# Optimization experiments

Hardware: AMD Instinct MI355X
Metric: run time of the kernel (lower is better)

## Reference

```python
"""Hybrid autoregressive decoder trunk, DEPTH layers with parallel head groups (Hymba-style).

Each layer: RMSNorm -> one combined input projection whose columns are partitioned among
  (A) differential attention (4 heads, ALiBi, causal, swept in 128-query blocks),
  (B) sliding-window GQA (window 128) with learned per-head sinks and ALiBi, banded blocks,
  (C) RWKV-7 time mixing (token shift, data-dependent decay, generalized delta-rule state),
-> per-group outputs concatenated (512 + 512 + 1024 = D_MODEL) -> one output projection -> residual add;
then RMSNorm -> SwiGLU FFN -> residual add. One final RMSNorm.
Input x: (BATCH, SEQ, D_MODEL) float32. Output: (BATCH, SEQ, D_MODEL).
"""
import math
import jax, jax.numpy as jnp
from jax import lax
import numpy as np

D_MODEL = 2048
BATCH = 1
SEQ = 8192
DEPTH = 4

DIFF_HEADS = 4
DIFF_QK_DIM = 64
DIFF_V_DIM = 2 * DIFF_QK_DIM
DIFF_WIDTH = DIFF_HEADS * DIFF_V_DIM
DIFF_QK_COLS = DIFF_HEADS * 2 * DIFF_QK_DIM
SWA_Q_HEADS = 8
SWA_KV_HEADS = 2
SWA_GROUP = SWA_Q_HEADS // SWA_KV_HEADS
SWA_HEAD_DIM = 64
SWA_WINDOW = 128
SWA_WIDTH = SWA_Q_HEADS * SWA_HEAD_DIM
SWA_KV_COLS = SWA_KV_HEADS * SWA_HEAD_DIM
RWKV_HEADS = 16
RWKV_HEAD_DIM = 64
RWKV_WIDTH = RWKV_HEADS * RWKV_HEAD_DIM
DECAY_LORA = 96
ICLR_LORA = 96
GATE_LORA = 256
RWKV_COLS = 3 * RWKV_WIDTH + DECAY_LORA + ICLR_LORA + GATE_LORA

MIX_WIDTH = DIFF_WIDTH + SWA_WIDTH + RWKV_WIDTH
IN_COLS = 2 * DIFF_QK_COLS + DIFF_WIDTH + SWA_WIDTH + 2 * SWA_KV_COLS + RWKV_COLS
FFN_HIDDEN = (8 * D_MODEL + 3 * 256 - 1) // (3 * 256) * 256

ALIBI_HEADS = DIFF_HEADS + SWA_Q_HEADS
Q_BLOCK = 128
NORM_EPS = 1e-5
RWKV_GN_EPS = 64e-5
NEG_INF = -1e30


def _split(z, sizes):
    out, start = [], 0
    for s in sizes:
        out.append(z[..., start:start + s])
        start += s
    return out


def rms_norm(x, g):
    xf = x.astype(jnp.float32)
    y = xf * lax.rsqrt(jnp.mean(xf * xf, axis=-1, keepdims=True) + NORM_EPS)
    return (y * g.astype(jnp.float32)).astype(x.dtype)


def alibi_slopes():
    idx = jnp.arange(1, ALIBI_HEADS + 1, dtype=jnp.float32)
    m = jnp.exp2(-8.0 * idx / ALIBI_HEADS)
    diff_idx = np.arange(2, ALIBI_HEADS, 3)
    swa_idx = np.setdiff1d(np.arange(ALIBI_HEADS), diff_idx)
    return m[diff_idx], m[swa_idx]


def token_shift(h, mu):
    prev = jnp.pad(h, ((0, 0), (1, 0), (0, 0)))[:, :-1]
    return h + (prev - h) * mu


def diff_attention(q, k, v, lam, lambda_init, subln_g, slopes):
    b, t = q.shape[:2]
    nblk = t // Q_BLOCK
    qf = q.astype(jnp.float32) * (DIFF_QK_DIM ** -0.5)
    kf = k.astype(jnp.float32)
    vf = v.astype(jnp.float32)
    q_blocks = jnp.moveaxis(qf.reshape(b, nblk, Q_BLOCK, DIFF_HEADS, 2, DIFF_QK_DIM), 1, 0)
    kpos = jnp.arange(t)

    def one_block(args):
        q_blk, blk = args
        s = jnp.einsum('bqhcd,bkhcd->bhcqk', q_blk, kf)
        qpos = blk * Q_BLOCK + jnp.arange(Q_BLOCK)
        dist = qpos[:, None] - kpos[None, :]
        s = s - slopes[None, :, None, None, None] * dist.astype(jnp.float32)
        s = jnp.where(dist >= 0, s, NEG_INF)
        p = jax.nn.softmax(s, axis=-1)
        w = p[:, :, 0] - lam * p[:, :, 1]
        return jnp.einsum('bhqk,bkhe->bqhe', w, vf)

    o = lax.map(one_block, (q_blocks, jnp.arange(nblk)))
    o = jnp.moveaxis(o, 0, 1).reshape(b, t, DIFF_HEADS, DIFF_V_DIM)
    o = o * lax.rsqrt(jnp.mean(o * o, axis=-1, keepdims=True) + NORM_EPS)
    o = o * subln_g.astype(jnp.float32) * (1.0 - lambda_init)
    return o.reshape(b, t, DIFF_WIDTH)


def sliding_window_attention(q, k, v, sinks, slopes):
    b, t = q.shape[:2]
    W = SWA_WINDOW
    nb = t // W
    qb = (q.astype(jnp.float32) * (SWA_HEAD_DIM ** -0.5)).reshape(
        b, nb, W, SWA_KV_HEADS, SWA_GROUP, SWA_HEAD_DIM)

    def band(z):
        zb = z.astype(jnp.float32).reshape(b, nb, W, SWA_KV_HEADS, SWA_HEAD_DIM)
        prev = jnp.pad(zb, ((0, 0), (1, 0), (0, 0), (0, 0), (0, 0)))[:, :-1]
        return jnp.concatenate([prev, zb], axis=2)

    kw, vw = band(k), band(v)
    s = jnp.einsum('bnqhgd,bnkhd->bnhgqk', qb, kw)
    i = jnp.arange(W)
    j = jnp.arange(2 * W)
    dist = i[:, None] + W - j[None, :]
    key_abs = jnp.arange(nb)[:, None, None] * W - W + j[None, None, :]
    valid = (dist >= 0) & (dist < W) & (key_abs >= 0)
    bias = -slopes.reshape(SWA_KV_HEADS, SWA_GROUP)[:, :, None, None] * dist.astype(jnp.float32)
    s = jnp.where(valid[None, :, None, None], s + bias, NEG_INF)
    sink = jnp.broadcast_to(
        sinks.astype(jnp.float32).reshape(SWA_KV_HEADS, SWA_GROUP)[None, None, :, :, None, None],
        s.shape[:-1] + (1,))
    p = jax.nn.softmax(jnp.concatenate([s, sink], axis=-1), axis=-1)[..., :-1]
    o = jnp.einsum('bnhgqk,bnkhd->bnqhgd', p, vw)
    return o.reshape(b, t, SWA_WIDTH)


def wkv7_scan(r, w, k, v, a, bvec):
    b, t, H, N = r.shape

    def step(S, inp):
        r_t, w_t, k_t, v_t, a_t, b_t = inp
        sa = jnp.einsum('bhvk,bhk->bhv', S, a_t)
        S = S * w_t[:, :, None, :] + sa[..., None] * b_t[:, :, None, :] + v_t[..., None] * k_t[:, :, None, :]
        return S, jnp.einsum('bhvk,bhk->bhv', S, r_t)

    xs = tuple(jnp.moveaxis(z, 1, 0) for z in (r, w, k, v, a, bvec))
    S0 = jnp.zeros((b, H, N, N), jnp.float32)
    _, y = lax.scan(step, S0, xs)
    return jnp.moveaxis(y, 0, 1)


def rwkv7_time_mix(feats, w0, w2, a0, a2, g2, k_k, k_a, r_k, ln_w, ln_b):
    b, t = feats.shape[:2]
    H, N = RWKV_HEADS, RWKV_HEAD_DIM
    f32 = jnp.float32
    r, k, v, wl, al, gl = _split(feats.astype(f32),
                                 [RWKV_WIDTH] * 3 + [DECAY_LORA, ICLR_LORA, GATE_LORA])
    logw = -jax.nn.softplus(-(w0.astype(f32) + jnp.tanh(wl) @ w2.astype(f32))) - 0.5
    decay = jnp.exp(-jnp.exp(logw))
    a = jax.nn.sigmoid(a0.astype(f32) + al @ a2.astype(f32))
    g = jax.nn.sigmoid(gl) @ g2.astype(f32)

    def hs(z):
        return z.reshape(b, t, H, N)

    kk = hs(k * k_k.astype(f32))
    kk = kk / jnp.maximum(jnp.sqrt(jnp.sum(kk * kk, axis=-1, keepdims=True)), 1e-12)
    k = k * (1.0 + (a - 1.0) * k_a.astype(f32))
    r4, k4, v4, a4 = hs(r), hs(k), hs(v), hs(a)
    y = wkv7_scan(r4, hs(decay), k4, v4, -kk, kk * a4)
    mu = jnp.mean(y, axis=-1, keepdims=True)
    var = jnp.mean(jnp.square(y - mu), axis=-1, keepdims=True)
    y = ((y - mu) * lax.rsqrt(var + RWKV_GN_EPS)).reshape(b, t, RWKV_WIDTH)
    y = y * ln_w.astype(f32) + ln_b.astype(f32)
    bonus = jnp.sum(r4 * k4 * r_k.astype(f32), axis=-1, keepdims=True) * v4
    y = y + bonus.reshape(b, t, RWKV_WIDTH)
    return y * g


def setup_inputs(seed: int = 0) -> dict:
    key = jax.random.key(seed)
    ks = jax.random.split(key, 22)
    f32 = jnp.float32
    L = DEPTH

    def nrm(k, shape, scale):
        return jax.random.normal(k, shape, f32) * scale

    return {
        'x': nrm(ks[0], (BATCH, SEQ, D_MODEL), 1.0),
        'attn_norm_g': 1.0 + nrm(ks[1], (L, D_MODEL), 0.02),
        'w_in': nrm(ks[2], (L, D_MODEL, IN_COLS), D_MODEL ** -0.5),
        'diff_lambda': nrm(ks[3], (L, 4, DIFF_QK_DIM), 0.1),
        'diff_subln_g': 1.0 + nrm(ks[4], (L, DIFF_V_DIM), 0.02),
        'swa_sinks': nrm(ks[5], (L, SWA_Q_HEADS), 0.5),
        'rwkv_mu': jax.random.uniform(ks[6], (L, RWKV_COLS), f32),
        'rwkv_w0': jax.random.uniform(ks[7], (L, RWKV_WIDTH), f32, minval=-5.0, maxval=0.0),
        'rwkv_w2': nrm(ks[8], (L, DECAY_LORA, RWKV_WIDTH), 0.3 * DECAY_LORA ** -0.5),
        'rwkv_a0': nrm(ks[9], (L, RWKV_WIDTH), 0.2),
        'rwkv_a2': nrm(ks[10], (L, ICLR_LORA, RWKV_WIDTH), 0.3 * ICLR_LORA ** -0.5),
        'rwkv_g2': nrm(ks[11], (L, GATE_LORA, RWKV_WIDTH), GATE_LORA ** -0.5),
        'rwkv_k_k': 0.85 + nrm(ks[12], (L, RWKV_WIDTH), 0.02),
        'rwkv_k_a': 1.0 + nrm(ks[13], (L, RWKV_WIDTH), 0.02),
        'rwkv_r_k': nrm(ks[14], (L, RWKV_HEADS, RWKV_HEAD_DIM), 0.1),
        'rwkv_ln_w': 1.0 + nrm(ks[15], (L, RWKV_WIDTH), 0.02),
        'rwkv_ln_b': nrm(ks[16], (L, RWKV_WIDTH), 0.02),
        'w_out': nrm(ks[17], (L, MIX_WIDTH, D_MODEL), MIX_WIDTH ** -0.5),
        'ffn_norm_g': 1.0 + nrm(ks[18], (L, D_MODEL), 0.02),
        'w_gate_up': nrm(ks[19], (L, D_MODEL, 2 * FFN_HIDDEN), D_MODEL ** -0.5),
        'w_down': nrm(ks[20], (L, FFN_HIDDEN, D_MODEL), FFN_HIDDEN ** -0.5),
        'final_norm_g': 1.0 + nrm(ks[21], (D_MODEL,), 0.02),
    }


def reference(x, attn_norm_g, w_in, diff_lambda, diff_subln_g, swa_sinks, rwkv_mu,
              rwkv_w0, rwkv_w2, rwkv_a0, rwkv_a2, rwkv_g2, rwkv_k_k, rwkv_k_a, rwkv_r_k,
              rwkv_ln_w, rwkv_ln_b, w_out, ffn_norm_g, w_gate_up, w_down, final_norm_g):
    b, t, _ = x.shape
    diff_slopes, swa_slopes = alibi_slopes()
    for l in range(DEPTH):
        h = rms_norm(x, attn_norm_g[l])
        proj = h @ w_in[l]
        qa, ka, va, qb, kb, vb, rw = _split(
            proj, [DIFF_QK_COLS, DIFF_QK_COLS, DIFF_WIDTH, SWA_WIDTH, SWA_KV_COLS, SWA_KV_COLS, RWKV_COLS])

        lambda_init = 0.8 - 0.6 * math.exp(-0.3 * l)
        lamv = diff_lambda[l].astype(jnp.float32)
        lam = jnp.exp(jnp.sum(lamv[0] * lamv[1])) - jnp.exp(jnp.sum(lamv[2] * lamv[3])) + lambda_init
        ya = diff_attention(qa.reshape(b, t, DIFF_HEADS, 2, DIFF_QK_DIM),
                            ka.reshape(b, t, DIFF_HEADS, 2, DIFF_QK_DIM),
                            va.reshape(b, t, DIFF_HEADS, DIFF_V_DIM),
                            lam, lambda_init, diff_subln_g[l], diff_slopes)

        yb = sliding_window_attention(qb.reshape(b, t, SWA_Q_HEADS, SWA_HEAD_DIM),
                                      kb.reshape(b, t, SWA_KV_HEADS, SWA_HEAD_DIM),
                                      vb.reshape(b, t, SWA_KV_HEADS, SWA_HEAD_DIM),
                                      swa_sinks[l], swa_slopes)

        feats = token_shift(rw, rwkv_mu[l])
        yc = rwkv7_time_mix(feats, rwkv_w0[l], rwkv_w2[l], rwkv_a0[l], rwkv_a2[l], rwkv_g2[l],
                            rwkv_k_k[l], rwkv_k_a[l], rwkv_r_k[l], rwkv_ln_w[l], rwkv_ln_b[l])

        mix = jnp.concatenate([ya.astype(x.dtype), yb.astype(x.dtype), yc.astype(x.dtype)], axis=-1)
        x = x + mix @ w_out[l]

        h = rms_norm(x, ffn_norm_g[l])
        gate, up = _split(h @ w_gate_up[l], [FFN_HIDDEN, FFN_HIDDEN])
        x = x + (jax.nn.silu(gate) * up) @ w_down[l]
    return rms_norm(x, final_norm_g)
```

## Files before the change

kernel.hip:

```cpp
#include <hip/hip_runtime.h>
#include <hip/hip_cooperative_groups.h>
#include <cstdio>
#include <cstdint>
namespace cg = cooperative_groups;

#define LAS __attribute__((address_space(3)))
typedef unsigned short bf16_t;
typedef short bf16x8 __attribute__((ext_vector_type(8)));
typedef float f32x4 __attribute__((ext_vector_type(4)));
typedef float f32x2 __attribute__((ext_vector_type(2)));
typedef float f32x16 __attribute__((ext_vector_type(16)));
typedef unsigned u32x4 __attribute__((ext_vector_type(4)));
typedef unsigned u32x2 __attribute__((ext_vector_type(2)));
typedef __bf16 bf16x2_t __attribute__((ext_vector_type(2)));

constexpr int M = 8192, DM = 2048, INC = 5824, INCP = 5888, FF = 5632, GU = 11264, RW0 = 2304, RWC = 3520;
constexpr int NL = 4, NCH = 64, CL = 128;
constexpr float EPS = 1e-5f, LOG2E = 1.4426950408889634f;
constexpr float QSC = 0.125f * LOG2E;

constexpr size_t MiB = 1u << 20;
constexpr size_t SZ_WIN = (size_t)INCP * DM * 2, SZ_WOUT = (size_t)DM * DM * 2, SZ_WGU = (size_t)GU * DM * 2, SZ_WDN = (size_t)DM * FF * 2;
constexpr size_t SZ_W2T = 1024 * 128 * 2, SZ_G2T = 1024 * 256 * 2;
constexpr size_t LW_WIN = 0, LW_WOUT = LW_WIN + SZ_WIN, LW_WGU = LW_WOUT + SZ_WOUT, LW_WDN = LW_WGU + SZ_WGU, LW_W2T = LW_WDN + SZ_WDN,
// ... 362 lines not shown
#pragma unroll
            for (int w2 = 1; w2 < 8; ++w2) m = fmaxf(m, kr[w2 * 8 + lane]);
            ((float*)(p->ws + WS_KNP))[(size_t)(gw >> 3) * 8 + lane] = m; }
        __syncthreads(); }
}

__device__ __forceinline__ void phase_prep2(KP p, int l, int gw, int NGW, int lane) {
    const float* KR = (const float*)(p->ws + WS_KR); const float* A = (const float*)(p->ws + WS_A);
    float* KF = (float*)(p->ws + WS_KF); float* AN = (float*)(p->ws + WS_AN); float* BB = (float*)(p->ws + WS_BB);
    const float* k_k = p->in[12] + l * 1024; const float* k_a = p->in[13] + l * 1024;
    const int c0 = 16 * lane;
    for (int t = gw; t < M; t += NGW) { const size_t o = (size_t)t * 1024 + c0; float n2 = 0.f; f32x4 kkv[4], kr[4], av[4];
#pragma unroll
        for (int q = 0; q < 4; ++q) { kr[q] = *(const f32x4*)(KR + o + 4 * q); av[q] = *(const f32x4*)(A + o + 4 * q); kkv[q] = kr[q] * *(const f32x4*)(k_k + c0 + 4 * q);
            n2 += (kkv[q][0] * kkv[q][0] + kkv[q][1] * kkv[q][1]) + (kkv[q][2] * kkv[q][2] + kkv[q][3] * kkv[q][3]); }
        n2 = quad_sum(n2); const float inv = 1.0f / fmaxf(sqrtf(n2), 1e-12f);
#pragma unroll
        for (int q = 0; q < 4; ++q) { const f32x4 kk = kkv[q] * inv; const f32x4 ka = *(const f32x4*)(k_a + c0 + 4 * q);
            *(f32x4*)(KF + o + 4 * q) = kr[q] * (1.0f + (av[q] - 1.0f) * ka); *(f32x4*)(AN + o + 4 * q) = -kk; *(f32x4*)(BB + o + 4 * q) = kk * av[q]; }
    }
}

template <int MODE>
__device__ __forceinline__ void scan_task(KP p, int l, LAS unsigned char* wl, int c, int h, int lane) {
    constexpr int NPV = MODE == 0 ? 1 : (MODE == 1 ? 2 : 3);
    constexpr int SB = 4;
    LAS float* vec = (LAS float*)wl;
    LAS float* ybuf = (LAS float*)(wl + 7 * SB * 256);
    const float* DECp = (const float*)(p->ws + WS_DEC); const float* Ap = (const float*)(p->ws + WS_A); const bf16_t* PROJ = (const bf16_t*)(p->ws + WS_PROJ);
    const int rb = lane >> 2, cb = lane & 3, t0 = c * CL;
    f32x2 s[4][8];
    if (MODE == 0) {
#pragma unroll
        for (int r = 0; r < 4; ++r)
#pragma unroll
            for (int q = 0; q < 8; ++q) { s[r][q].x = (4 * rb + r == 16 * cb + 2 * q) ? 1.f : 0.f; s[r][q].y = (4 * rb + r == 16 * cb + 2 * q + 1) ? 1.f : 0.f; }
    } else if (MODE == 1) {
#pragma unroll
        for (int r = 0; r < 4; ++r)
#pragma unroll
            for (int q = 0; q < 8; ++q) s[r][q] = (f32x2){0.f, 0.f};
    } else {
        const float* SI = (const float*)(p->ws + WS_SI) + ((size_t)(h * NCH + c)) * 4096;
#pragma unroll
        for (int x = 0; x < 16; ++x) { const f32x4 v = *(const f32x4*)(SI + (16 * cb + x) * 64 + 4 * rb);
#pragma unroll
            for (int r = 0; r < 4; ++r) { if (x & 1) s[r][x >> 1].y = v[r]; else s[r][x >> 1].x = v[r]; } }
    }
    const int lst = lane >> 4, lq = lane & 15;
    const f32x4 kk4 = *(const f32x4*)(p->in[12] + l * 1024 + 64 * h + 4 * lq), ka4 = *(const f32x4*)(p->in[13] + l * 1024 + 64 * h + 4 * lq);
    f32x4 lnw4 = (f32x4){0.f, 0.f, 0.f, 0.f}, lnb4 = lnw4, rk4 = lnw4;
    if (MODE == 2) { lnw4 = *(const f32x4*)(p->in[15] + l * 1024 + 64 * h + 4 * lq); lnb4 = *(const f32x4*)(p->in[16] + l * 1024 + 64 * h + 4 * lq); rk4 = *(const f32x4*)(p->in[14] + l * 1024 + 64 * h + 4 * lq); }
    const size_t goff = (size_t)(t0 + lst) * 1024 + 64 * h + 4 * lq;
    const int pvo[3] = {1024, 2048, 0};
    f32x4 mu4[NPV];
#pragma unroll
    for (int v = 0; v < NPV; ++v) mu4[v] = *(const f32x4*)(p->in[6] + (size_t)l * RWC + pvo[v] + 64 * h + 4 * lq);
    const bf16_t* pj = PROJ + (size_t)(t0 + lst) * INCP + RW0 + 64 * h + 4 * lq;
    const float* Gp = (const float*)(p->ws + WS_G);
    struct Pre { f32x4 dec, a, g; u32x2 cur[NPV], prv[NPV]; };
    Pre pA, pB;
#define SCAN_LOAD(P_, SBI) do { if ((SBI) < CL / SB) { const size_t ro = (size_t)(SB * (SBI)); P_.dec = *(const f32x4*)(DECp + goff + ro * 1024); P_.a = *(const f32x4*)(Ap + goff + ro * 1024); \
        if constexpr (MODE == 2) P_.g = *(const f32x4*)(Gp + goff + ro * 1024); \
        const bool first = (t0 + (int)ro + lst) == 0; \
        _Pragma("unroll") for (int v = 0; v < NPV; ++v) { P_.cur[v] = *(const u32x2*)(pj + ro * INCP + pvo[v]); P_.prv[v] = first ? (u32x2){0u, 0u} : *(const u32x2*)(pj + ro * INCP + pvo[v] - INCP); } } } while (0)
#define SCAN_SHIFT(P_, V) ({ const f32x4 c_ = (f32x4){bflo(P_.cur[V].x), bfhi(P_.cur[V].x), bflo(P_.cur[V].y), bfhi(P_.cur[V].y)}, q_ = (f32x4){bflo(P_.prv[V].x), bfhi(P_.prv[V].x), bflo(P_.prv[V].y), bfhi(P_.prv[V].y)}; c_ + (q_ - c_) * mu4[V]; })
#define SCAN_STAGE(P_) do { const f32x4 kr = SCAN_SHIFT(P_, 0), av = P_.a; const f32x4 kkv = kr * kk4; \
        float n2 = (kkv[0] * kkv[0] + kkv[1] * kkv[1]) + (kkv[2] * kkv[2] + kkv[3] * kkv[3]); n2 = row16_sum(n2); \
        const float inv = __builtin_amdgcn_rsqf(fmaxf(n2, 1e-24f)); const f32x4 kkn = kkv * inv; \
        LAS float* vw = vec + lst * 64 + 4 * lq; \
        *(LAS f32x4*)(vw + 0 * SB * 64) = P_.dec; *(LAS f32x4*)(vw + 1 * SB * 64) = -kkn; *(LAS f32x4*)(vw + 2 * SB * 64) = kkn * av; \
        if constexpr (MODE != 0) { *(LAS f32x4*)(vw + 3 * SB * 64) = kr * (1.0f + (av - 1.0f) * ka4); *(LAS f32x4*)(vw + 4 * SB * 64) = SCAN_SHIFT(P_, 1); } \
        if constexpr (MODE == 2) { *(LAS f32x4*)(vw + 5 * SB * 64) = SCAN_SHIFT(P_, 2); *(LAS f32x4*)(vw + 6 * SB * 64) = P_.g; } } while (0)
    SCAN_LOAD(pA, 0); SCAN_LOAD(pB, 1);
    for (int sb = 0; sb < CL / SB; ++sb) {
        if (sb & 1) { SCAN_STAGE(pB); SCAN_LOAD(pB, sb + 2); } else { SCAN_STAGE(pA); SCAN_LOAD(pA, sb + 2); }
#pragma unroll 1
        for (int st = 0; st < SB; ++st) {
            const LAS float* vb = vec + st * 64 + 16 * cb;
            float sa[4];
            {   f32x2 a2[8];
#pragma unroll
                for (int q = 0; q < 4; ++q) { const f32x4 y = *(const LAS f32x4*)(vb + 1 * SB * 64 + 4 * q); a2[2 * q] = (f32x2){y[0], y[1]}; a2[2 * q + 1] = (f32x2){y[2], y[3]}; }
#pragma unroll
                for (int r = 0; r < 4; ++r) { f32x2 a = s[r][0] * a2[0];
#pragma unroll
                    for (int q = 1; q < 8; ++q) a = s[r][q] * a2[q] + a;
                    sa[r] = quad_sum(a.x + a.y); } }
            f32x4 vv = (f32x4){0.f, 0.f, 0.f, 0.f};
            if (MODE != 0) vv = *(const LAS f32x4*)(vec + (4 * SB + st) * 64 + 4 * rb);
#pragma unroll
            for (int q = 0; q < 4; ++q) { const f32x4 w4 = *(const LAS f32x4*)(vb + 0 * SB * 64 + 4 * q), b4 = *(const LAS f32x4*)(vb + 2 * SB * 64 + 4 * q);
                const f32x2 w0 = (f32x2){w4[0], w4[1]}, w1 = (f32x2){w4[2], w4[3]}, b0 = (f32x2){b4[0], b4[1]}, b1 = (f32x2){b4[2], b4[3]};
                if (MODE == 0) {
#pragma unroll
                    for (int r = 0; r < 4; ++r) { s[r][2 * q] = s[r][2 * q] * w0 + b0 * sa[r]; s[r][2 * q + 1] = s[r][2 * q + 1] * w1 + b1 * sa[r]; }
                } else { const f32x4 k4 = *(const LAS f32x4*)(vb + 3 * SB * 64 + 4 * q); const f32x2 k0 = (f32x2){k4[0], k4[1]}, k1 = (f32x2){k4[2], k4[3]};
#pragma unroll
                    for (int r = 0; r < 4; ++r) { s[r][2 * q] = s[r][2 * q] * w0 + (b0 * sa[r] + k0 * vv[r]); s[r][2 * q + 1] = s[r][2 * q + 1] * w1 + (b1 * sa[r] + k1 * vv[r]); }
                } }
            if (MODE == 2) {
                f32x2 r2[8];
#pragma unroll
                for (int q = 0; q < 4; ++q) { const f32x4 x = *(const LAS f32x4*)(vb + 5 * SB * 64 + 4 * q); r2[2 * q] = (f32x2){x[0], x[1]}; r2[2 * q + 1] = (f32x2){x[2], x[3]}; }
                f32x4 yv;
#pragma unroll
                for (int r = 0; r < 4; ++r) { f32x2 a = s[r][0] * r2[0];
#pragma unroll
                    for (int q = 1; q < 8; ++q) a = s[r][q] * r2[q] + a;
                    yv[r] = quad_sum(a.x + a.y); }
                if (cb == 0) *(LAS f32x4*)(ybuf + st * 64 + 4 * rb) = yv;
            }
        }
        if (MODE == 2) {
            bf16_t* MIX = (bf16_t*)(p->ws + WS_MIX);
            const int t = t0 + SB * sb + lst; const LAS float* vr = vec + lst * 64 + 4 * lq;
            const f32x4 y = *(const LAS f32x4*)(ybuf + lst * 64 + 4 * lq), rr = *(const LAS f32x4*)(vr + 5 * SB * 64), kk = *(const LAS f32x4*)(vr + 3 * SB * 64),
                        vv = *(const LAS f32x4*)(vr + 4 * SB * 64), g = *(const LAS f32x4*)(vr + 6 * SB * 64);
            const float mean = row16_sum((y[0] + y[1]) + (y[2] + y[3])) * (1.0f / 64.0f);
            const f32x4 d = y - mean;
            const float var = row16_sum((d[0] * d[0] + d[1] * d[1]) + (d[2] * d[2] + d[3] * d[3])) * (1.0f / 64.0f);
            const f32x4 rkk = rr * kk * rk4;
            const float bon = row16_sum((rkk[0] + rkk[1]) + (rkk[2] + rkk[3]));
            const f32x4 o = (d * __builtin_amdgcn_rsqf(var + 64e-5f) * lnw4 + lnb4 + vv * bon) * g;
            u32x2 wv; wv.x = cvtpk(o[0], o[1]); wv.y = cvtpk(o[2], o[3]);
            *(u32x2*)(MIX + (size_t)t * DM + 1024 + 64 * h + 4 * lq) = wv;
        }
    }
    if (MODE == 0) { float* dst = (float*)(p->ws + WS_PB) + ((size_t)(h * NCH + c)) * 4096;
#pragma unroll
        for (int r = 0; r < 4; ++r)
#pragma unroll
            for (int q = 0; q < 4; ++q) *(f32x4*)(dst + (4 * rb + r) * 64 + 16 * cb + 4 * q) = (f32x4){s[r][2 * q].x, s[r][2 * q].y, s[r][2 * q + 1].x, s[r][2 * q + 1].y}; }
    if (MODE == 1) { float* dst = (float*)(p->ws + WS_UB) + ((size_t)(h * NCH + c)) * 4096;
#pragma unroll
        for (int x = 0; x < 16; ++x) { f32x4 v;
#pragma unroll
            for (int r = 0; r < 4; ++r) v[r] = (x & 1) ? s[r][x >> 1].y : s[r][x >> 1].x;
            *(f32x4*)(dst + (16 * cb + x) * 64 + 4 * rb) = v; } }
}

#undef SCAN_LOAD
#undef SCAN_SHIFT
#undef SCAN_STAGE
__device__ __forceinline__ void s2_head(KP p, LAS unsigned char* lds, int h, const int tid) {
    const float* PB = (const float*)(p->ws + WS_PB) + (size_t)h * NCH * 4096; const float* UT = (const float*)(p->ws + WS_UB) + (size_t)h * NCH * 4096;
    float* SI = (float*)(p->ws + WS_SI) + (size_t)h * NCH * 4096;
    const int lane = tid & 63, w = __builtin_amdgcn_readfirstlane(tid >> 6), n = lane & 31, lh = lane >> 5, to = (w >> 1) & 1, ti = w & 1;
    static_assert((NCH - 1) % 3 == 0, "three rotating prefetch buffers");
    if (w >= 4) {
        for (int c = 0; c < NCH - 1; ++c) __syncthreads();
    } else {
        f32x16 sreg, ua, ub, uc2; float pa[32], pb[32], pc2[32];
#pragma unroll
        for (int r = 0; r < 16; ++r) sreg[r] = 0.f;
        const int offu = (32 * to + 4 * lh) * 64 + 32 * ti + n, offp = (4 * lh) * 64 + 32 * to + n;
#define S2_LOAD(CH, U_, P_) do { const int ch_ = (CH) < NCH - 1 ? (CH) : NCH - 2; const float* pb_ = PB + (size_t)ch_ * 4096 + offp; const float* ub_ = UT + (size_t)ch_ * 4096 + offu; \
        _Pragma("unroll") for (int r = 0; r < 16; ++r) { const int cr = ((r & 3) + 8 * (r >> 2)) * 64; U_[r] = ub_[cr]; P_[r] = pb_[cr]; P_[16 + r] = pb_[2048 + cr]; } } while (0)
#define S2_STEP(C, UC_, PC_, UN_, PN_) do { \
        {   float* si = SI + (size_t)(C) * 4096 + offu; \
            _Pragma("unroll") for (int r = 0; r < 16; ++r) si[((r & 3) + 8 * (r >> 2)) * 64] = sreg[r]; } \
        LAS f32x4* ex = (LAS f32x4*)(lds + ((C) & 1) * 16384); \
        _Pragma("unroll") for (int q = 0; q < 4; ++q) ex[(w * 4 + q) * 64 + lane] = (f32x4){sreg[4 * q], sreg[4 * q + 1], sreg[4 * q + 2], sreg[4 * q + 3]}; \
        __syncthreads(); \
        S2_LOAD((C) + 2, UN_, PN_); \
        f32x16 preg; \
        _Pragma("unroll") for (int q = 0; q < 4; ++q) { const f32x4 v = ex[((w ^ 2) * 4 + q) * 64 + lane]; preg[4 * q] = v[0]; preg[4 * q + 1] = v[1]; preg[4 * q + 2] = v[2]; preg[4 * q + 3] = v[3]; } \
        f32x16 acc = UC_; \
        if (to == 0) { \
            _Pragma("unroll") for (int r = 0; r < 16; ++r) acc = __builtin_amdgcn_mfma_f32_32x32x2f32(PC_[r], sreg[r], acc, 0, 0, 0); \
            _Pragma("unroll") for (int r = 0; r < 16; ++r) acc = __builtin_amdgcn_mfma_f32_32x32x2f32(PC_[16 + r], preg[r], acc, 0, 0, 0); \
        } else { \
            _Pragma("unroll") for (int r = 0; r < 16; ++r) acc = __builtin_amdgcn_mfma_f32_32x32x2f32(PC_[r], preg[r], acc, 0, 0, 0); \
            _Pragma("unroll") for (int r = 0; r < 16; ++r) acc = __builtin_amdgcn_mfma_f32_32x32x2f32(PC_[16 + r], sreg[r], acc, 0, 0, 0); } \
        sreg = acc; } while (0)
        S2_LOAD(0, ua, pa); S2_LOAD(1, ub, pb);
#pragma unroll 1
        for (int c = 0; c < NCH - 1; c += 3) {
            S2_STEP(c, ua, pa, uc2, pc2);
            S2_STEP(c + 1, ub, pb, ua, pa);
            S2_STEP(c + 2, uc2, pc2, ub, pb);
        }
        {   float* si = SI + (size_t)(NCH - 1) * 4096 + offu;
#pragma unroll
            for (int r = 0; r < 16; ++r) si[((r & 3) + 8 * (r >> 2)) * 64] = sreg[r]; }
#undef S2_LOAD
#undef S2_STEP
    }
    __syncthreads();
}

template <int DV, bool SWA>
__device__ __forceinline__ void attn_unit(LAS unsigned char* lds, const bf16_t* Q, const bf16_t* Kp, const bf16_t* VT, float slope2, int q0, float sink2,
                                          float* Of32, float* MLp, bf16_t* Obf, const int tid, int kt_lo, int kt_hi, float kn) {
    constexpr int KROW = 144, KTILE = 64 * KROW, VTILE = DV * KROW, BUF = KTILE + VTILE, NVL = DV / 64;
    const int lane = tid & 63, w = __builtin_amdgcn_readfirstlane(tid >> 6), r32 = lane & 31, hi = lane >> 5;
    const int qpos = q0 + 32 * w + r32;
    bf16x8 qf[4];
#pragma unroll
    for (int j = 0; j < 4; ++j) qf[j] = *(const bf16x8*)(Q + (size_t)qpos * INCP + 16 * j + 8 * hi);
    int kt0 = kt_lo, kt1 = kt_hi;
    if (!SWA) {
        float qq = 0.f, qk = 0.f;
#pragma unroll
        for (int j = 0; j < 4; ++j) { const bf16x8 kf = *(const bf16x8*)(Kp + (size_t)qpos * INCP + 16 * j + 8 * hi);
#pragma unroll
            for (int e = 0; e < 8; ++e) { const float qv = bf2f((unsigned short)qf[j][e]), kv = bf2f((unsigned short)kf[e]); qq += qv * qv; qk += qv * kv; } }
        qq = xor32_sum(qq); qk = xor32_sum(qk);
        const float dneed = (sqrtf(qq) * kn - qk + 45.0f) / slope2;
        float kneed = (float)qpos - dneed;
        kneed = fminf(kneed, dppm<0xB1>(kneed)); kneed = fminf(kneed, dppm<0x4E>(kneed)); kneed = fminf(kneed, dppm<0x141>(kneed)); kneed = fminf(kneed, dppm<0x140>(kneed));
        LAS float* red = (LAS float*)(lds + 2 * BUF);
        if ((lane & 15) == 0) red[w * 4 + (lane >> 4)] = kneed;
        __syncthreads();
        float km = red[0];
#pragma unroll
        for (int i = 1; i < 32; ++i) km = fminf(km, red[i]);
        const int ktw = km <= 0.f ? 0 : ((int)km >> 6);
        kt0 = ktw > kt_lo ? ktw : kt_lo;
    }
    const int qlo = q0 + 32 * w, qhi = qlo + 31;
    f32x16 o[DV / 32];
#pragma unroll
    for (int d = 0; d < DV / 32; ++d)
#pragma unroll
        for (int r = 0; r < 16; ++r) o[d][r] = 0.f;
    float mrun = 0.f, lsum = 0.f;
    const int krow = tid >> 3, kch = tid & 7;
    u32x4 kreg, vreg[NVL];
    if (kt0 <= kt1) {   const int k0 = 64 * kt0; kreg = *(const u32x4*)(Kp + (size_t)(k0 + krow) * INCP + 8 * kch);
#pragma unroll
        for (int i = 0; i < NVL; ++i) { const int idx = tid + 512 * i; vreg[i] = *(const u32x4*)(VT + (size_t)(idx >> 3) * M + k0 + 8 * (idx & 7)); } }
    for (int kt = kt0; kt <= kt1; ++kt) {
        LAS unsigned char* buf = lds + ((kt - kt0) & 1) * BUF;
        *(LAS u32x4*)(buf + krow * KROW + 16 * kch) = kreg;
#pragma unroll
        for (int i = 0; i < NVL; ++i) { const int idx = tid + 512 * i; *(LAS u32x4*)(buf + KTILE + (idx >> 3) * KROW + 16 * (idx & 7)) = vreg[i]; }
        __syncthreads();
        if (kt < kt1) { const int k0 = 64 * (kt + 1); kreg = *(const u32x4*)(Kp + (size_t)(k0 + krow) * INCP + 8 * kch);
#pragma unroll
            for (int i = 0; i < NVL; ++i) { const int idx = tid + 512 * i; vreg[i] = *(const u32x4*)(VT + (size_t)(idx >> 3) * M + k0 + 8 * (idx & 7)); } }
        const int k0 = 64 * kt;
        bool act = k0 <= qhi; if (SWA) act = act && (k0 + 63 >= qlo - 127);
        if (act) {
            f32x16 p0, p1;
            {   const float c0 = slope2 * (float)(k0 + 4 * hi - qpos) - mrun, c1 = c0 + 32.0f * slope2;
#pragma unroll
                for (int r = 0; r < 16; ++r) { const float cr = (float)((r & 3) + 8 * (r >> 2)); p0[r] = __builtin_fmaf(slope2, cr, c0); p1[r] = __builtin_fmaf(slope2, cr, c1); } }
#pragma unroll
            for (int j = 0; j < 4; ++j) { const bf16x8 a0 = *(const LAS bf16x8*)(buf + r32 * KROW + 32 * j + 16 * hi), a1 = *(const LAS bf16x8*)(buf + (r32 + 32) * KROW + 32 * j + 16 * hi);
                p0 = __builtin_amdgcn_mfma_f32_32x32x16_bf16(a0, qf[j], p0, 0, 0, 0); p1 = __builtin_amdgcn_mfma_f32_32x32x16_bf16(a1, qf[j], p1, 0, 0, 0); }
            bool need_mask = k0 + 63 > qlo; if (SWA) need_mask = need_mask || (qhi - k0 >= 128);
            if (need_mask) {
#pragma unroll
                for (int r = 0; r < 16; ++r) { const int kv = k0 + (r & 3) + 8 * (r >> 2) + 4 * hi; const int d0 = qpos - kv, d1 = d0 - 32;
                    bool ok0 = d0 >= 0, ok1 = d1 >= 0; if (SWA) { ok0 = ok0 && d0 < 128; ok1 = ok1 && d1 < 128; }
                    p0[r] = ok0 ? p0[r] : -1e30f; p1[r] = ok1 ? p1[r] : -1e30f; } }
            float mx = fmaxf(p0[0], p1[0]);
#pragma unroll
            for (int r = 1; r < 16; ++r) mx = fmaxf(mx, fmaxf(p0[r], p1[r]));
            mx = xor32_max(mx);
            if (__builtin_amdgcn_ballot_w64(mx > 8.0f) != 0ull) {
                const float d = fmaxf(mx, 0.f), f = __builtin_amdgcn_exp2f(-d); mrun += d; lsum *= f;
#pragma unroll
                for (int r = 0; r < 16; ++r) { p0[r] -= d; p1[r] -= d; }
#pragma unroll
                for (int dd = 0; dd < DV / 32; ++dd)
#pragma unroll
// ... 72 lines not shown
__device__ __forceinline__ unsigned xb_ld(unsigned* p)              { return __hip_atomic_load(p, __ATOMIC_RELAXED, __HIP_MEMORY_SCOPE_AGENT); }
__device__ __forceinline__ unsigned xb_add(unsigned* p, unsigned v) { return __hip_atomic_fetch_add(p, v, __ATOMIC_RELAXED, __HIP_MEMORY_SCOPE_AGENT); }
__device__ __forceinline__ unsigned xb_xcc_id() { return (unsigned)__builtin_amdgcn_s_getreg((3 << 11) | 20) & 0xFu; }
#define XB_SPIN(cond, bar) do { unsigned _sp = 0; while (cond) { __builtin_amdgcn_s_sleep(1); \
    if ((++_sp & 255u) == 0u) { if (xb_ld(&(bar)[XB_TMO])) break; if (_sp > XB_SPIN_CAP) { atomicAdd(&(bar)[XB_TMO], 1u); break; } } } } while (0)
__device__ __forceinline__ void xcd_barrier_complete(unsigned* bar, unsigned x, unsigned& nloc, unsigned& nx) {
    const unsigned G = gridDim.x;
    unsigned sum, cnt, mine, sp = 0u;
    for (;;) {
        sum = 0u; cnt = 0u; mine = 0u;
#pragma unroll
        for (unsigned j = 0; j < 16; ++j) { const unsigned c = xb_ld(&bar[XB_XCNT(j)]); sum += c; cnt += (c > 0u) ? 1u : 0u; mine = (j == x) ? c : mine; }
        if (sum == G) break;
        __builtin_amdgcn_s_sleep(1);
        if ((++sp & 255u) == 0u) { if (xb_ld(&bar[XB_TMO])) break; if (sp > XB_SPIN_CAP) { atomicAdd(&bar[XB_TMO], 1u); break; } }
    }
    nloc = mine > 0u ? mine : 1u; nx = cnt > 0u ? cnt : 1u;
}
__device__ __forceinline__ void xcd_barrier(unsigned* bar, volatile LAS unsigned* st, const int tid) {
    asm volatile("s_waitcnt vmcnt(0)" ::: "memory");
    __syncthreads();
    if (tid == 0) {
        const unsigned x = xb_xcc_id();
        __builtin_amdgcn_s_waitcnt(0);
        unsigned nloc = st[0], nx = st[1];
        if (nloc == 0u) { xcd_barrier_complete(bar, x, nloc, nx); st[0] = nloc; st[1] = nx; }
        const unsigned old = xb_add(&bar[XB_XSUB(x)], 1u);
        const unsigned gen = old / nloc;
        if (old + 1u == (gen + 1u) * nloc) {
            __builtin_amdgcn_fence(__ATOMIC_RELEASE, "agent");
            asm volatile("s_waitcnt vmcnt(0)" ::: "memory");
            const unsigned og = xb_add(&bar[XB_TOP], 1u);
            const unsigned tg = og / nx;
            if (og + 1u == (tg + 1u) * nx) xb_add(&bar[XB_TOPGEN], 1u);
            else XB_SPIN(xb_ld(&bar[XB_TOPGEN]) == tg, bar);
            __builtin_amdgcn_fence(__ATOMIC_ACQUIRE, "agent");
            xb_add(&bar[XB_XGEN(x)], 1u);
            asm volatile("s_waitcnt vmcnt(0)" ::: "memory");
        } else {
            XB_SPIN(xb_ld(&bar[XB_XGEN(x)]) == gen, bar);
            __builtin_amdgcn_fence(__ATOMIC_ACQUIRE, "agent");
            asm volatile("s_waitcnt vmcnt(0)" ::: "memory");
        }
    }
    __syncthreads();
}

#ifndef DUPBAR
#define DUPBAR 1
#endif
#define GSYNC() do { FRESH(); for (int rb_ = 0; rb_ < DUPBAR; ++rb_) xcd_barrier((unsigned*)(p->ws + WS_CTL) + 4096, (volatile LAS unsigned*)(lds + LDS_BYTES - 32), tid); } while (0)
#define PTRS() unsigned* ctl = (unsigned*)(p->ws + WS_CTL); bf16_t* XB = (bf16_t*)(p->ws + WS_XB); bf16_t* PROJ = (bf16_t*)(p->ws + WS_PROJ); bf16_t* MIX = (bf16_t*)(p->ws + WS_MIX); bf16_t* H = (bf16_t*)(p->ws + WS_H); \
    float* ssqA = (float*)(p->ws + WS_SSQA); float* ssqB = (float*)(p->ws + WS_SSQB); unsigned char* wb = p->ws + WS_W + (size_t)l * LW_STRIDE; (void)ctl; (void)XB; (void)PROJ; (void)MIX; (void)H; (void)ssqA; (void)ssqB; (void)wb
#define FRESH() KP p = fresh_params(); int G = gridDim.x, bx = blockIdx.x; asm volatile("" : "+s"(G), "+s"(bx)); const int NGW = G * 8; (void)NGW; const int tid = fresh_tid(wave0), lane = tid & 63, wave = __builtin_amdgcn_readfirstlane(tid >> 6), gw = bx * 8 + wave; (void)lane; (void)gw
template <int L> __device__ __forceinline__ void layer_body(LAS unsigned char* lds, const int wave0) {
    constexpr int l = L;

#ifndef DUP1
#define DUP1 1
#endif
        for (int rep = 0; rep < DUP1; ++rep) {   if (rep) GSYNC(); FRESH(); PTRS(); pg8::Gemm g{XB, (const bf16_t*)(wb + LW_WIN), M, INCP, DM}; pg8::StaticOrder S; S.init(M, INCP, G, bx);
            pg8::EpiProj E{PROJ, INCP, ssqA};
            pg8::gemm_phase<pg8::EpiProj, pg8::StaticOrder, true, true>(lds, g, S, E, tid); }
        GSYNC();
#ifndef DUP234
#define DUP234 1
#endif
        for (int rep = 0; rep < DUP234; ++rep) { if (rep) GSYNC(); FRESH(); phase_prep1(p, l, lds, gw, NGW, wave, lane); }
        GSYNC();
        {   FRESH(); PTRS(); pg8::Gemm g{(const bf16_t*)(p->ws + WS_AW), (const bf16_t*)(wb + LW_W2T), M, 1024, 128}; pg8::StaticOrder S; S.init(M, 1024, G, bx);
            pg8::EpiLora<0> E{(float*)(p->ws + WS_DEC), p->in[7] + l * 1024};
            pg8::gemm_phase<pg8::EpiLora<0>, pg8::StaticOrder, true, true>(lds, g, S, E, tid); }
        {   FRESH(); PTRS(); pg8::Gemm g{(const bf16_t*)(p->ws + WS_AA), (const bf16_t*)(wb + LW_A2T), M, 1024, 128}; pg8::StaticOrder S; S.init(M, 1024, G, (bx + 128) % G);
            pg8::EpiLora<1> E{(float*)(p->ws + WS_A), p->in[9] + l * 1024};
            pg8::gemm_phase<pg8::EpiLora<1>, pg8::StaticOrder, true, true>(lds, g, S, E, tid); }
        {   FRESH(); PTRS(); pg8::Gemm g{(const bf16_t*)(p->ws + WS_AG), (const bf16_t*)(wb + LW_G2T), M, 1024, 256}; pg8::StaticOrder S; S.init(M, 1024, G, (bx + 128) % G);
            pg8::EpiLora<2> E{(float*)(p->ws + WS_G), nullptr};
            pg8::gemm_phase<pg8::EpiLora<2>, pg8::StaticOrder, true, true>(lds, g, S, E, tid); }
        GSYNC();
        {   FRESH(); LAS unsigned char* wl = lds + wave * 14336;
#ifndef DUP57
#define DUP57 1
#endif
            for (int rep = 0; rep < DUP57; ++rep) for (int it = gw; it < 2 * NCH * 16; it += NGW) { const int mode = it & 1, ch = it >> 1, c = ch % NCH, h = ch / NCH;
                if (mode == 0) scan_task<0>(p, l, wl, c, h, lane); else scan_task<1>(p, l, wl, c, h, lane); } }
        GSYNC();
#ifndef DUP6
#define DUP6 1
#endif
        for (int rep = 0; rep < DUP6; ++rep) {   if (rep) GSYNC(); FRESH(); PTRS(); LAS int* slot = (LAS int*)(lds + LDS_BYTES - 64);
            LAS float* knl = (LAS float*)(lds + LDS_BYTES - 128);
            {   LAS float* kr = (LAS float*)lds; const float* knp = (const float*)(p->ws + WS_KNP); const int g = tid & 7, part = tid >> 3; float m = 0.f;
                for (int b2 = part; b2 < G; b2 += 64) m = fmaxf(m, knp[(size_t)b2 * 8 + g]);
                kr[part * 8 + g] = m; __syncthreads();
                if (tid < 8) { float mm = kr[tid]; for (int q2 = 1; q2 < 64; ++q2) mm = fmaxf(mm, kr[q2 * 8 + tid]); knl[tid] = mm; }
                __syncthreads(); }
            const float* sinks = p->in[5] + l * 8;
            for (;;) {
                if (tid == 0) *slot = (int)atomicAdd(ctl + 64 * (l + 1) + 16 * rep, 1u);
                __syncthreads();
                const int it = *slot;
                __syncthreads();
                if (it >= 912) break;
                if (it < 16) {
#ifndef NO_S2
                    s2_head(p, lds, it, tid);
#endif
                }
                else if (it < 656) { const int d = it - 16, h = 3 - d / 160, u = d % 160, c = u & 1, v = u >> 1; int qb, seg;
                    if (v < 32) { qb = 31 - (v >> 2); seg = v & 3; } else if (v < 56) { const int w2 = v - 32; qb = 23 - w2 / 3; seg = w2 % 3; }
                    else if (v < 72) { const int w2 = v - 56; qb = 15 - (w2 >> 1); seg = w2 & 1; } else { qb = 79 - v; seg = 0; }
                    const float slope2 = exp2f(-2.0f * (float)(h + 1)) * LOG2E;
                    const float kn = sqrtf(knl[h * 2 + c]);
                    const int kt1 = 4 * qb + 3, klo = 32 * seg, khi = (klo + 31 < kt1) ? klo + 31 : kt1;
                    attn_unit<128, false>(lds, PROJ + h * 128 + c * 64, PROJ + 512 + h * 128 + c * 64, (const bf16_t*)(p->ws + WS_VAT) + (size_t)(h * 128) * M, slope2, qb * 256, 0.f,
                                          (float*)(p->ws + WS_OD) + (size_t)seg * M * 1024 + h * 256 + c * 128, (float*)(p->ws + WS_ML) + (size_t)seg * M * 16 + h * 4 + c * 2, nullptr, tid, klo, khi, kn); }
                else { const int s = it - 656, hq = s & 7, qb = s >> 3;
                    const int aidx = (hq >> 1) * 3 + (hq & 1);
                    const float slope2 = exp2f(-8.0f * (float)(aidx + 1) / 12.0f) * LOG2E;
                    const int q0 = qb * 256;
                    attn_unit<64, true>(lds, PROJ + 1536 + hq * 64, PROJ + 2048 + (hq >> 2) * 64, (const bf16_t*)(p->ws + WS_VBT) + (size_t)((hq >> 2) * 64) * M, slope2, q0, sinks[hq] * LOG2E,
                                        nullptr, nullptr, MIX + 512 + hq * 64, tid, q0 >= 128 ? (q0 - 128) / 64 : 0, (q0 + 255) / 64, 0.f); }
            } }
        GSYNC();
        {   FRESH();
            if (wave < 4) {
                LAS unsigned char* wl = lds + wave * 14336;
                for (int rep = 0; rep < DUP57; ++rep) for (int it = bx * 4 + wave; it < NCH * 16; it += G * 4) { const int c = it % NCH, h = it / NCH; scan_task<2>(p, l, wl, c, h, lane); }
            } else {
                phase_diffcombine(p, l, bx * 4 + (wave - 4), G * 4, lane);
                if (l + 1 < NL) { LAS float* scr = (LAS float*)(lds + 4 * 14336 + (wave - 4) * 8448);
                    for (int r = bx * 4 + (wave - 4); r < CONV_ITEMS; r += G * 4) convert_item(p, l + 1 < NL ? l + 1 : l, r, scr, lane); }
            } }
        GSYNC();
        {   FRESH(); PTRS(); pg8::Gemm g{MIX, (const bf16_t*)(wb + LW_WOUT), M, DM, DM}; pg8::StaticOrder S; S.init(M, DM, G, bx);
            pg8::EpiResid E{p->out, XB, ssqB};
            pg8::gemm_phase<pg8::EpiResid, pg8::StaticOrder, true, true>(lds, g, S, E, tid); }
        GSYNC();
        for (int rep = 0; rep < DUP1; ++rep) {   if (rep) GSYNC(); FRESH(); PTRS(); pg8::Gemm g{XB, (const bf16_t*)(wb + LW_WGU), M, GU, DM}; pg8::StaticOrder S; S.init(M, GU, G, bx);
            pg8::EpiSwiGLU E{H, ssqB};
            pg8::gemm_phase<pg8::EpiSwiGLU, pg8::StaticOrder, true, true>(lds, g, S, E, tid); }
        GSYNC();
        {   FRESH(); PTRS(); pg8::Gemm g{H, (const bf16_t*)(wb + LW_WDN), M, DM, FF}; pg8::StaticOrder S; S.init(M, DM, G, bx);
            pg8::EpiResid E{p->out, XB, ssqA};
            pg8::gemm_phase<pg8::EpiResid, pg8::StaticOrder, true, true>(lds, g, S, E, tid); }
        GSYNC();
    }

__global__ void __launch_bounds__(512, 2) fwd_megakernel(Params p_unused) {
    extern __shared__ __attribute__((aligned(16))) unsigned char lds_raw[];
    LAS unsigned char* lds = (LAS unsigned char*)lds_raw;
    cg::grid_group grid = cg::this_grid();
    const int wave0 = __builtin_amdgcn_readfirstlane((int)threadIdx.x >> 6);
    if (threadIdx.x < 16) ((LAS unsigned*)(lds + LDS_BYTES - 64))[threadIdx.x] = 0u;
    if (threadIdx.x == 0) xb_add((unsigned*)(p_unused.ws + WS_CTL) + 4096 + XB_XCNT(xb_xcc_id()), 1u);
    __syncthreads();

#ifndef DUP0
#define DUP0 1
#endif
    for (int rep = 0; rep < DUP0; ++rep) { FRESH(); phase0(p, lds, gw, NGW, wave, lane); __syncthreads(); }
    grid.sync();

    layer_body<0>(lds, wave0); layer_body<1>(lds, wave0); layer_body<2>(lds, wave0); layer_body<3>(lds, wave0);
    {   FRESH(); const int l = 0; PTRS(); const float* gf = p->in[21];
        for (int m = gw; m < M; m += NGW) { const float rs = rsqrtf(wave_sum(lane < 32 ? ssqA[(size_t)m * 32 + lane] : 0.f) * (1.0f / DM) + EPS);
#pragma unroll
            for (int j = 0; j < 8; ++j) { const size_t o = (size_t)m * DM + j * 256 + lane * 4; const f32x4 v = *(const f32x4*)(p->out + o); const f32x4 gv = *(const f32x4*)(gf + j * 256 + lane * 4);
                *(f32x4*)(p->out + o) = v * rs * gv; } } }
}

extern "C" void kernel_launch(void* const* d_in, const int* in_sizes, int n_in, void* d_out, int out_size, void* d_ws, size_t ws_size, hipStream_t stream) {
    static int grid = 0;
    if (grid == 0) {
        if (n_in != 22 || out_size != M * DM || ws_size < WS_END) { fprintf(stderr, "kernel_launch: unexpected shapes (n_in %d out %d ws %zu need %zu)\n", n_in, out_size, ws_size, (size_t)WS_END); grid = -1; return; }
        int dev = 0, cus = 0, per_cu = 0;
        hipGetDevice(&dev); hipDeviceGetAttribute(&cus, hipDeviceAttributeMultiprocessorCount, dev);
        hipFuncSetAttribute((const void*)fwd_megakernel, hipFuncAttributeMaxDynamicSharedMemorySize, LDS_BYTES);
        hipOccupancyMaxActiveBlocksPerMultiprocessor(&per_cu, (const void*)fwd_megakernel, 512, LDS_BYTES);
        if (per_cu < 1) { fprintf(stderr, "kernel_launch: occupancy query says %d blocks per CU\n", per_cu); per_cu = 1; }
        (void)hipGetLastError();
        grid = cus;
    }
    if (grid < 0) return;
    hipMemsetAsync((char*)d_ws + WS_CTL, 0, 65536, stream);
    Params p{};
    for (int i = 0; i < 22; ++i) p.in[i] = (const float*)d_in[i];
    p.out = (float*)d_out; p.ws = (unsigned char*)d_ws;
    void* args[] = {&p};
    hipError_t e = hipLaunchCooperativeKernel((const void*)fwd_megakernel, dim3(grid), dim3(512), args, LDS_BYTES, stream);
    if (e != hipSuccess) fprintf(stderr, "cooperative launch failed: %s (grid %d)\n", hipGetErrorString(e), grid);
}
```

Before: 5.212 ms.

## Split RWKV chunk-state scan across two workgroups per head and interleave reductions

The sequential inter-chunk state propagation (s2_head) for each RWKV head is split into two independent column halves, so 32 work items replace 16 in the dynamic attention queue. Each block now does half the MFMA work per chunk and combines the partial products through LDS. The within-chunk scan reductions are reordered so the four row accumulations run interleaved with explicit DPP cross-lane sums, exposing more instruction-level parallelism. The state-update FMAs are restructured the same way. The trade-off is duplicated loads of the P matrix and extra scheduling items in exchange for a shorter serial critical path per head.

```diff
diff --git a/kernel.hip b/kernel.hip
--- a/kernel.hip
+++ b/kernel.hip
@@ -468,33 +468,56 @@
             {   f32x2 a2[8];
 #pragma unroll
                 for (int q = 0; q < 4; ++q) { const f32x4 y = *(const LAS f32x4*)(vb + 1 * SB * 64 + 4 * q); a2[2 * q] = (f32x2){y[0], y[1]}; a2[2 * q + 1] = (f32x2){y[2], y[3]}; }
-#pragma unroll
-                for (int r = 0; r < 4; ++r) { f32x2 a = s[r][0] * a2[0];
-#pragma unroll
-                    for (int q = 1; q < 8; ++q) a = s[r][q] * a2[q] + a;
-                    sa[r] = quad_sum(a.x + a.y); } }
+                f32x2 c0[4];
+#pragma unroll
+                for (int r = 0; r < 4; ++r) c0[r] = s[r][0] * a2[0];
+#pragma unroll
+                for (int q = 1; q < 8; ++q)
+#pragma unroll
+                    for (int r = 0; r < 4; ++r) c0[r] = s[r][q] * a2[q] + c0[r];
+                float e[4];
+#pragma unroll
+                for (int r = 0; r < 4; ++r) e[r] = c0[r].x + c0[r].y;
+#pragma unroll
+                for (int r = 0; r < 4; ++r) e[r] += dpp_xor1(e[r]);
+#pragma unroll
+                for (int r = 0; r < 4; ++r) sa[r] = e[r] + dpp_xor2(e[r]); }
             f32x4 vv = (f32x4){0.f, 0.f, 0.f, 0.f};
             if (MODE != 0) vv = *(const LAS f32x4*)(vec + (4 * SB + st) * 64 + 4 * rb);
 #pragma unroll
             for (int q = 0; q < 4; ++q) { const f32x4 w4 = *(const LAS f32x4*)(vb + 0 * SB * 64 + 4 * q), b4 = *(const LAS f32x4*)(vb + 2 * SB * 64 + 4 * q);
                 const f32x2 w0 = (f32x2){w4[0], w4[1]}, w1 = (f32x2){w4[2], w4[3]}, b0 = (f32x2){b4[0], b4[1]}, b1 = (f32x2){b4[2], b4[3]};
-                if (MODE == 0) {
-#pragma unroll
-                    for (int r = 0; r < 4; ++r) { s[r][2 * q] = s[r][2 * q] * w0 + b0 * sa[r]; s[r][2 * q + 1] = s[r][2 * q + 1] * w1 + b1 * sa[r]; }
-                } else { const f32x4 k4 = *(const LAS f32x4*)(vb + 3 * SB * 64 + 4 * q); const f32x2 k0 = (f32x2){k4[0], k4[1]}, k1 = (f32x2){k4[2], k4[3]};
-#pragma unroll
-                    for (int r = 0; r < 4; ++r) { s[r][2 * q] = s[r][2 * q] * w0 + (b0 * sa[r] + k0 * vv[r]); s[r][2 * q + 1] = s[r][2 * q + 1] * w1 + (b1 * sa[r] + k1 * vv[r]); }
-                } }
+                f32x2 k0 = (f32x2){0.f, 0.f}, k1 = k0;
+                if (MODE != 0) { const f32x4 k4 = *(const LAS f32x4*)(vb + 3 * SB * 64 + 4 * q); k0 = (f32x2){k4[0], k4[1]}; k1 = (f32x2){k4[2], k4[3]}; }
+#pragma unroll
+                for (int hf = 0; hf < 2; ++hf) { const f32x2 bh = hf ? b1 : b0, kh = hf ? k1 : k0, wh = hf ? w1 : w0;
+                    f32x2 tt[4];
+#pragma unroll
+                    for (int r = 0; r < 4; ++r) tt[r] = bh * sa[r];
+                    if (MODE != 0) {
+#pragma unroll
+                        for (int r = 0; r < 4; ++r) tt[r] = kh * vv[r] + tt[r]; }
+#pragma unroll
+                    for (int r = 0; r < 4; ++r) s[r][2 * q + hf] = s[r][2 * q + hf] * wh + tt[r]; } }
             if (MODE == 2) {
                 f32x2 r2[8];
 #pragma unroll
                 for (int q = 0; q < 4; ++q) { const f32x4 x = *(const LAS f32x4*)(vb + 5 * SB * 64 + 4 * q); r2[2 * q] = (f32x2){x[0], x[1]}; r2[2 * q + 1] = (f32x2){x[2], x[3]}; }
                 f32x4 yv;
-#pragma unroll
-                for (int r = 0; r < 4; ++r) { f32x2 a = s[r][0] * r2[0];
-#pragma unroll
-                    for (int q = 1; q < 8; ++q) a = s[r][q] * r2[q] + a;
-                    yv[r] = quad_sum(a.x + a.y); }
+                f32x2 c0[4];
+#pragma unroll
+                for (int r = 0; r < 4; ++r) c0[r] = s[r][0] * r2[0];
+#pragma unroll
+                for (int q = 1; q < 8; ++q)
+#pragma unroll
+                    for (int r = 0; r < 4; ++r) c0[r] = s[r][q] * r2[q] + c0[r];
+                float e[4];
+#pragma unroll
+                for (int r = 0; r < 4; ++r) e[r] = c0[r].x + c0[r].y;
+#pragma unroll
+                for (int r = 0; r < 4; ++r) e[r] += dpp_xor1(e[r]);
+#pragma unroll
+                for (int r = 0; r < 4; ++r) yv[r] = e[r] + dpp_xor2(e[r]);
                 if (cb == 0) *(LAS f32x4*)(ybuf + st * 64 + 4 * rb) = yv;
             }
         }
@@ -529,37 +552,31 @@
 #undef SCAN_LOAD
 #undef SCAN_SHIFT
 #undef SCAN_STAGE
-__device__ __forceinline__ void s2_head(KP p, LAS unsigned char* lds, int h, const int tid) {
+__device__ __forceinline__ void s2_head(KP p, LAS unsigned char* lds, int h, int ti, const int tid) {
     const float* PB = (const float*)(p->ws + WS_PB) + (size_t)h * NCH * 4096; const float* UT = (const float*)(p->ws + WS_UB) + (size_t)h * NCH * 4096;
     float* SI = (float*)(p->ws + WS_SI) + (size_t)h * NCH * 4096;
-    const int lane = tid & 63, w = __builtin_amdgcn_readfirstlane(tid >> 6), n = lane & 31, lh = lane >> 5, to = (w >> 1) & 1, ti = w & 1;
+    const int lane = tid & 63, w = __builtin_amdgcn_readfirstlane(tid >> 6), n = lane & 31, lh = lane >> 5, to = (w >> 1) & 1, tj = w & 1;
     static_assert((NCH - 1) % 3 == 0, "three rotating prefetch buffers");
     if (w >= 4) {
         for (int c = 0; c < NCH - 1; ++c) __syncthreads();
     } else {
-        f32x16 sreg, ua, ub, uc2; float pa[32], pb[32], pc2[32];
-#pragma unroll
-        for (int r = 0; r < 16; ++r) sreg[r] = 0.f;
-        const int offu = (32 * to + 4 * lh) * 64 + 32 * ti + n, offp = (4 * lh) * 64 + 32 * to + n;
+        f32x16 breg, ua, ub, uc2; float pa[16], pb[16], pc2[16];
+#pragma unroll
+        for (int r = 0; r < 16; ++r) breg[r] = 0.f;
+        const int offu = (32 * to + 4 * lh) * 64 + 32 * ti + n, offp = (32 * tj + 4 * lh) * 64 + 32 * to + n, offs = (32 * tj + 4 * lh) * 64 + 32 * ti + n;
 #define S2_LOAD(CH, U_, P_) do { const int ch_ = (CH) < NCH - 1 ? (CH) : NCH - 2; const float* pb_ = PB + (size_t)ch_ * 4096 + offp; const float* ub_ = UT + (size_t)ch_ * 4096 + offu; \
-        _Pragma("unroll") for (int r = 0; r < 16; ++r) { const int cr = ((r & 3) + 8 * (r >> 2)) * 64; U_[r] = ub_[cr]; P_[r] = pb_[cr]; P_[16 + r] = pb_[2048 + cr]; } } while (0)
+        _Pragma("unroll") for (int r = 0; r < 16; ++r) { const int cr = ((r & 3) + 8 * (r >> 2)) * 64; U_[r] = tj == 0 ? ub_[cr] : 0.f; P_[r] = pb_[cr]; } } while (0)
 #define S2_STEP(C, UC_, PC_, UN_, PN_) do { \
-        {   float* si = SI + (size_t)(C) * 4096 + offu; \
-            _Pragma("unroll") for (int r = 0; r < 16; ++r) si[((r & 3) + 8 * (r >> 2)) * 64] = sreg[r]; } \
+        if (to == 0) { float* si = SI + (size_t)(C) * 4096 + offs; \
+            _Pragma("unroll") for (int r = 0; r < 16; ++r) si[((r & 3) + 8 * (r >> 2)) * 64] = breg[r]; } \
+        f32x16 acc = UC_; \
+        _Pragma("unroll") for (int r = 0; r < 16; ++r) acc = __builtin_amdgcn_mfma_f32_32x32x2f32(PC_[r], breg[r], acc, 0, 0, 0); \
         LAS f32x4* ex = (LAS f32x4*)(lds + ((C) & 1) * 16384); \
-        _Pragma("unroll") for (int q = 0; q < 4; ++q) ex[(w * 4 + q) * 64 + lane] = (f32x4){sreg[4 * q], sreg[4 * q + 1], sreg[4 * q + 2], sreg[4 * q + 3]}; \
+        _Pragma("unroll") for (int q = 0; q < 4; ++q) ex[(w * 4 + q) * 64 + lane] = (f32x4){acc[4 * q], acc[4 * q + 1], acc[4 * q + 2], acc[4 * q + 3]}; \
         __syncthreads(); \
         S2_LOAD((C) + 2, UN_, PN_); \
-        f32x16 preg; \
-        _Pragma("unroll") for (int q = 0; q < 4; ++q) { const f32x4 v = ex[((w ^ 2) * 4 + q) * 64 + lane]; preg[4 * q] = v[0]; preg[4 * q + 1] = v[1]; preg[4 * q + 2] = v[2]; preg[4 * q + 3] = v[3]; } \
-        f32x16 acc = UC_; \
-        if (to == 0) { \
-            _Pragma("unroll") for (int r = 0; r < 16; ++r) acc = __builtin_amdgcn_mfma_f32_32x32x2f32(PC_[r], sreg[r], acc, 0, 0, 0); \
-            _Pragma("unroll") for (int r = 0; r < 16; ++r) acc = __builtin_amdgcn_mfma_f32_32x32x2f32(PC_[16 + r], preg[r], acc, 0, 0, 0); \
-        } else { \
-            _Pragma("unroll") for (int r = 0; r < 16; ++r) acc = __builtin_amdgcn_mfma_f32_32x32x2f32(PC_[r], preg[r], acc, 0, 0, 0); \
-            _Pragma("unroll") for (int r = 0; r < 16; ++r) acc = __builtin_amdgcn_mfma_f32_32x32x2f32(PC_[16 + r], sreg[r], acc, 0, 0, 0); } \
-        sreg = acc; } while (0)
+        _Pragma("unroll") for (int q = 0; q < 4; ++q) { const f32x4 v0 = ex[((tj * 2) * 4 + q) * 64 + lane], v1 = ex[((tj * 2 + 1) * 4 + q) * 64 + lane]; \
+            breg[4 * q] = v0[0] + v1[0]; breg[4 * q + 1] = v0[1] + v1[1]; breg[4 * q + 2] = v0[2] + v1[2]; breg[4 * q + 3] = v0[3] + v1[3]; } } while (0)
         S2_LOAD(0, ua, pa); S2_LOAD(1, ub, pb);
 #pragma unroll 1
         for (int c = 0; c < NCH - 1; c += 3) {
@@ -567,9 +584,9 @@
             S2_STEP(c + 1, ub, pb, ua, pa);
             S2_STEP(c + 2, uc2, pc2, ub, pb);
         }
-        {   float* si = SI + (size_t)(NCH - 1) * 4096 + offu;
-#pragma unroll
-            for (int r = 0; r < 16; ++r) si[((r & 3) + 8 * (r >> 2)) * 64] = sreg[r]; }
+        if (to == 0) { float* si = SI + (size_t)(NCH - 1) * 4096 + offs;
+#pragma unroll
+            for (int r = 0; r < 16; ++r) si[((r & 3) + 8 * (r >> 2)) * 64] = breg[r]; }
 #undef S2_LOAD
 #undef S2_STEP
     }
@@ -808,7 +825,10 @@
 #ifndef DUP57
 #define DUP57 1
 #endif
-            for (int rep = 0; rep < DUP57; ++rep) for (int it = gw; it < 2 * NCH * 16; it += NGW) { const int mode = it & 1, ch = it >> 1, c = ch % NCH, h = ch / NCH;
+#ifndef DUP5
+#define DUP5 1
+#endif
+            for (int rep = 0; rep < DUP57 * DUP5; ++rep) for (int it = gw; it < 2 * NCH * 16; it += NGW) { const int mode = it & 1, ch = it >> 1, c = ch % NCH, h = ch / NCH;
                 if (mode == 0) scan_task<0>(p, l, wl, c, h, lane); else scan_task<1>(p, l, wl, c, h, lane); } }
         GSYNC();
 #ifndef DUP6
@@ -827,13 +847,13 @@
                 __syncthreads();
                 const int it = *slot;
                 __syncthreads();
-                if (it >= 912) break;
-                if (it < 16) {
+                if (it >= 928) break;
+                if (it < 32) {
 #ifndef NO_S2
-                    s2_head(p, lds, it, tid);
+                    s2_head(p, lds, it >> 1, it & 1, tid);
 #endif
                 }
-                else if (it < 656) { const int d = it - 16, h = 3 - d / 160, u = d % 160, c = u & 1, v = u >> 1; int qb, seg;
+                else if (it < 672) { const int d = it - 32, h = 3 - d / 160, u = d % 160, c = u & 1, v = u >> 1; int qb, seg;
                     if (v < 32) { qb = 31 - (v >> 2); seg = v & 3; } else if (v < 56) { const int w2 = v - 32; qb = 23 - w2 / 3; seg = w2 % 3; }
                     else if (v < 72) { const int w2 = v - 56; qb = 15 - (w2 >> 1); seg = w2 & 1; } else { qb = 79 - v; seg = 0; }
                     const float slope2 = exp2f(-2.0f * (float)(h + 1)) * LOG2E;
@@ -841,7 +861,7 @@
                     const int kt1 = 4 * qb + 3, klo = 32 * seg, khi = (klo + 31 < kt1) ? klo + 31 : kt1;
                     attn_unit<128, false>(lds, PROJ + h * 128 + c * 64, PROJ + 512 + h * 128 + c * 64, (const bf16_t*)(p->ws + WS_VAT) + (size_t)(h * 128) * M, slope2, qb * 256, 0.f,
                                           (float*)(p->ws + WS_OD) + (size_t)seg * M * 1024 + h * 256 + c * 128, (float*)(p->ws + WS_ML) + (size_t)seg * M * 16 + h * 4 + c * 2, nullptr, tid, klo, khi, kn); }
-                else { const int s = it - 656, hq = s & 7, qb = s >> 3;
+                else { const int s = it - 672, hq = s & 7, qb = s >> 3;
                     const int aidx = (hq >> 1) * 3 + (hq & 1);
                     const float slope2 = exp2f(-8.0f * (float)(aidx + 1) / 12.0f) * LOG2E;
                     const int q0 = qb * 256;
```

New measurement: 5.174 ms. Within noise of the previous version (-0.7%).
